# Kernel tuning notes

Measured on AMD Instinct MI355X. Metric: run time of the kernel, lower is better.

The kernel has to match this reference:

```python
import math
import jax, jax.numpy as jnp
from jax import lax

D_MODEL = 1024
BATCH = 8
SEQ = 4096
DEPTH = 4

CHUNK = 64
Q_BLOCK = 128
D_FF = 2816
NORM_EPS = 1e-6

A_HEADS = 4
A_QK_DIM = 64
A_V_DIM = 2 * A_QK_DIM
A_WIDTH = A_HEADS * A_V_DIM
A_COLS = 3 * A_WIDTH

B_HEAD_DIM = 64
B_WIDTH = D_MODEL - A_WIDTH
B_HEADS = B_WIDTH // B_HEAD_DIM
B_DECAY_RANK = 64
B_A_RANK = 64
B_GATE_RANK = 128
B_VRES_RANK = 32
B_LN_EPS = 64e-5
B_COLS = 3 * B_WIDTH + B_DECAY_RANK + B_A_RANK + B_GATE_RANK
B_SPLITS = [B_WIDTH, 2 * B_WIDTH, 3 * B_WIDTH, 3 * B_WIDTH + B_DECAY_RANK,
            3 * B_WIDTH + B_DECAY_RANK + B_A_RANK]
EVEN_IN = A_COLS + B_COLS

C_HEADS = 4
C_QK_DIM = D_MODEL // C_HEADS
C_V_DIM = 2 * C_QK_DIM
C_QK_WIDTH = C_HEADS * C_QK_DIM
C_V_WIDTH = C_HEADS * C_V_DIM
ODD_IN = 2 * C_QK_WIDTH + 2 * C_V_WIDTH

N_EVEN = (DEPTH + 1) // 2
N_ODD = DEPTH // 2


def rms_norm(x, g, eps=NORM_EPS):
    xf = x.astype(jnp.float32)
    y = xf * lax.rsqrt(jnp.mean(xf * xf, axis=-1, keepdims=True) + eps)
    return (y * g.astype(jnp.float32)).astype(x.dtype)


def swiglu(x, w_gu, w_d):
    gate, up = jnp.split(x @ w_gu, 2, axis=-1)
    return (jax.nn.silu(gate) * up) @ w_d


def token_shift(z, mu):
    z_prev = jnp.pad(z, ((0, 0), (1, 0), (0, 0)))[:, :-1]
    return z + (z_prev - z) * mu


def diff_attention(q, k, v, lam):
    S_ = q.shape[1]
    q = q * (A_QK_DIM ** -0.5)
    slopes = 2.0 ** (-8.0 / A_HEADS * jnp.arange(1, A_HEADS + 1, dtype=jnp.float32))
    pos = jnp.arange(S_)
    chunk_id = pos // CHUNK
    outs = []
    for s0 in range(0, S_, Q_BLOCK):
        kend = s0 + Q_BLOCK
        scores = jnp.einsum('bqhmd,bkhmd->bhmqk', q[:, s0:kend], k[:, :kend]).astype(jnp.float32)
        dist = jnp.abs(pos[s0:kend][:, None] - pos[:kend][None, :]).astype(jnp.float32)
        bias = -slopes[:, None, None, None] * dist
        allowed = chunk_id[:kend][None, :] <= chunk_id[s0:kend][:, None]
        scores = jnp.where(allowed, scores + bias, -jnp.inf)
        p = jax.nn.softmax(scores, axis=-1)
        p = p[:, :, 0] - lam * p[:, :, 1]
        outs.append(jnp.einsum('bhqk,bkhe->bqhe', p.astype(v.dtype), v[:, :kend]))
    return jnp.concatenate(outs, axis=1)


def rwkv7_recurrence(r, w, k, v, kk, a):
    Bn, _, H, N = r.shape

    def step(state, inp):
        r_t, w_t, k_t, v_t, kk_t, a_t = inp
        sa = jnp.einsum('bhvk,bhk->bhv', state, -kk_t)
        state = (state * w_t[:, :, None, :]
                 + sa[..., None] * (kk_t * a_t)[:, :, None, :]
                 + v_t[..., None] * k_t[:, :, None, :])
        return state, jnp.einsum('bhvk,bhk->bhv', state, r_t)

    xs = tuple(jnp.moveaxis(t, 1, 0) for t in (r, w, k, v, kk, a))
    state0 = jnp.zeros((Bn, H, N, N), jnp.float32)
    _, y = lax.scan(step, state0, xs)
    return jnp.moveaxis(y, 0, 1)


def head_group_norm(y, w, b):
    Bn, S_ = y.shape[:2]
    mean = jnp.mean(y, axis=-1, keepdims=True)
    var = jnp.mean(jnp.square(y - mean), axis=-1, keepdims=True)
    yn = (y - mean) * lax.rsqrt(var + B_LN_EPS)
    return yn.reshape(Bn, S_, -1) * w + b


def rwkv7_time_mix(zb, mu, vec, w_up, a_up, g_up, v_first, vres):
    Bn, S_, _ = zb.shape
    f32 = jnp.float32
    zs = token_shift(zb.astype(f32), mu.astype(f32))
    r, k, v, xw, xa, xg = jnp.split(zs, B_SPLITS, axis=-1)
    w0, a0, k_k, k_a, r_k, ln_w, ln_b = vec.astype(f32)
    w = -jax.nn.softplus(-(w0 + jnp.tanh(xw) @ w_up.astype(f32))) - 0.5
    decay = jnp.exp(-jnp.exp(w))
    if vres is not None:
        v0, v_down, v_up = vres
        v = v + (v_first - v) * jax.nn.sigmoid(v0.astype(f32) + (v @ v_down.astype(f32)) @ v_up.astype(f32))
    a = jax.nn.sigmoid(a0 + xa @ a_up.astype(f32))
    g = jax.nn.sigmoid(xg) @ g_up.astype(f32)
    heads = lambda t: t.reshape(Bn, S_, B_HEADS, B_HEAD_DIM)
    kk = heads(k * k_k)
    kk = kk / jnp.maximum(jnp.sqrt(jnp.sum(kk * kk, axis=-1, keepdims=True)), 1e-12)
    k = k * (1.0 + (a - 1.0) * k_a)
    rh, kh, vh = heads(r), heads(k), heads(v)
    y = rwkv7_recurrence(rh, heads(decay), kh, vh, kk, heads(a))
    y = head_group_norm(y, ln_w, ln_b)
    r_k_h = r_k.reshape(B_HEADS, B_HEAD_DIM)
    bonus = jnp.sum(rh * kh * r_k_h, axis=-1, keepdims=True) * vh
    y = y + bonus.reshape(Bn, S_, B_WIDTH)
    return y * g, v


def diff_rwkv_mixer(h, w_in, w_out, lam_vecs, subln, lam_init, mu, vec, w_up, a_up, g_up, v_first, vres):
    Bn, S_, _ = h.shape
    z = h @ w_in
    za, zb = z[..., :A_COLS], z[..., A_COLS:]
    qa, ka, va = jnp.split(za, 3, axis=-1)
    qa = qa.reshape(Bn, S_, A_HEADS, 2, A_QK_DIM)
    ka = ka.reshape(Bn, S_, A_HEADS, 2, A_QK_DIM)
    va = va.reshape(Bn, S_, A_HEADS, A_V_DIM)
    lv = lam_vecs.astype(jnp.float32)
    lam = jnp.exp(jnp.sum(lv[0] * lv[1])) - jnp.exp(jnp.sum(lv[2] * lv[3])) + lam_init
    oa = diff_attention(qa, ka, va, lam)
    oa = rms_norm(oa, subln) * (1.0 - lam_init)
    ob, v_b = rwkv7_time_mix(zb, mu, vec, w_up, a_up, g_up, v_first, vres)
    mix = jnp.concatenate([oa.reshape(Bn, S_, A_WIDTH), ob.astype(h.dtype)], axis=-1)
    return mix @ w_out, v_b


def retention(q, k, v):
    Bn, S_, H, _ = q.shape
    dk, dv = q.shape[-1], v.shape[-1]
    n_chunks = S_ // CHUNK
    log_g = jnp.log(1.0 - 2.0 ** (-5.0 - jnp.arange(H, dtype=jnp.float32)))
    idx = jnp.arange(CHUNK, dtype=jnp.float32)
    intra = jnp.exp(log_g[:, None, None] * jnp.abs(idx[:, None] - idx[None, :]))
    q_decay = jnp.exp(log_g[:, None] * (idx + 1.0))
    k_decay = jnp.exp(log_g[:, None] * (CHUNK - 1.0 - idx))
    chunk_decay = jnp.exp(log_g * CHUNK)

    def to_chunks(t):
        return t.reshape(Bn, n_chunks, CHUNK, H, t.shape[-1]).transpose(1, 0, 3, 2, 4)

    def step(state, inp):
        qc, kc, vc = inp
        scores = jnp.einsum('bhid,bhjd->bhij', qc, kc) * intra
        y = (jnp.einsum('bhij,bhjv->bhiv', scores, vc)
             + jnp.einsum('bhid,bhdv->bhiv', qc, state) * q_decay[:, :, None])
        state = (state * chunk_decay[:, None, None]
                 + jnp.einsum('bhjd,bhjv->bhdv', kc * k_decay[:, :, None], vc))
        return state, y

    state0 = jnp.zeros((Bn, H, dk, dv), jnp.float32)
    _, y = lax.scan(step, state0, (to_chunks(q), to_chunks(k), to_chunks(v)))
    return y.transpose(1, 0, 3, 2, 4).reshape(Bn, S_, H, dv)


def retention_mixer(h, w_in, w_out):
    Bn, S_, _ = h.shape
    z = (h @ w_in).astype(jnp.float32)
    q, k, v, g = jnp.split(z, [C_QK_WIDTH, 2 * C_QK_WIDTH, 2 * C_QK_WIDTH + C_V_WIDTH], axis=-1)
    q = q.reshape(Bn, S_, C_HEADS, C_QK_DIM)
    k = k.reshape(Bn, S_, C_HEADS, C_QK_DIM) * (C_QK_DIM ** -0.5)
    v = v.reshape(Bn, S_, C_HEADS, C_V_DIM)
    y = retention(q, k, v)
    y = y * lax.rsqrt(jnp.mean(y * y, axis=-1, keepdims=True) + NORM_EPS)
    y = jax.nn.silu(g) * y.reshape(Bn, S_, C_V_WIDTH)
    return y.astype(h.dtype) @ w_out


def setup_inputs(seed: int = 0) -> dict:
    key = jax.random.key(seed)
    ks = jax.random.split(key, 24)
    nrm = lambda k, shape, s: s * jax.random.normal(k, shape, jnp.float32)
    x = nrm(ks[0], (BATCH, SEQ, D_MODEL), 1.0)
    norms = 1.0 + nrm(ks[1], (DEPTH, 6, D_MODEL), 0.05)
    ffn_wgu = nrm(ks[2], (DEPTH, 2, D_MODEL, 2 * D_FF), D_MODEL ** -0.5)
    ffn_wd = nrm(ks[3], (DEPTH, 2, D_FF, D_MODEL), D_FF ** -0.5)
    even_w_in = nrm(ks[4], (N_EVEN, D_MODEL, EVEN_IN), D_MODEL ** -0.5)
    even_w_out = nrm(ks[5], (N_EVEN, D_MODEL, D_MODEL), D_MODEL ** -0.5)
    diff_lam = nrm(ks[6], (N_EVEN, 4, A_QK_DIM), 0.1)
    diff_subln = 1.0 + nrm(ks[7], (N_EVEN, A_V_DIM), 0.05)
    rwkv_mu = jax.random.uniform(ks[8], (N_EVEN, B_COLS), jnp.float32)
    vshape = (N_EVEN, B_WIDTH)
    w0 = jnp.linspace(-6.0, -1.0, B_WIDTH, dtype=jnp.float32)[None, :] + nrm(ks[9], vshape, 0.1)
    a0 = nrm(ks[10], vshape, 0.1)
    k_k = 0.85 + nrm(ks[11], vshape, 0.05)
    k_a = 1.0 + nrm(ks[12], vshape, 0.05)
    r_k = nrm(ks[13], vshape, 0.1)
    ln_w = 1.0 + nrm(ks[14], vshape, 0.05)
    ln_b = nrm(ks[15], vshape, 0.02)
    rwkv_vec = jnp.stack([w0, a0, k_k, k_a, r_k, ln_w, ln_b], axis=1)
    rwkv_w_up = nrm(ks[16], (N_EVEN, B_DECAY_RANK, B_WIDTH), 0.1 * B_DECAY_RANK ** -0.5)
    rwkv_a_up = nrm(ks[17], (N_EVEN, B_A_RANK, B_WIDTH), 0.5 * B_A_RANK ** -0.5)
    rwkv_g_up = nrm(ks[18], (N_EVEN, B_GATE_RANK, B_WIDTH), B_GATE_RANK ** -0.5)
    rwkv_v0 = nrm(ks[19], (N_EVEN - 1, B_WIDTH), 0.1)
    rwkv_v_down = nrm(ks[20], (N_EVEN - 1, B_WIDTH, B_VRES_RANK), B_WIDTH ** -0.5)
    rwkv_v_up = nrm(ks[21], (N_EVEN - 1, B_VRES_RANK, B_WIDTH), 0.5 * B_VRES_RANK ** -0.5)
    odd_w_in = nrm(ks[22], (N_ODD, D_MODEL, ODD_IN), D_MODEL ** -0.5)
    odd_w_out = nrm(ks[23], (N_ODD, C_V_WIDTH, D_MODEL), C_V_WIDTH ** -0.5)
    return {'x': x, 'norms': norms, 'ffn_wgu': ffn_wgu, 'ffn_wd': ffn_wd,
            'even_w_in': even_w_in, 'even_w_out': even_w_out,
            'diff_lam': diff_lam, 'diff_subln': diff_subln,
            'rwkv_mu': rwkv_mu, 'rwkv_vec': rwkv_vec,
            'rwkv_w_up': rwkv_w_up, 'rwkv_a_up': rwkv_a_up, 'rwkv_g_up': rwkv_g_up,
            'rwkv_v0': rwkv_v0, 'rwkv_v_down': rwkv_v_down, 'rwkv_v_up': rwkv_v_up,
# ... rest of the reference not shown
```

## Files before the change

### kernel.hip

```cpp
#include <hip/hip_runtime.h>
#include <hip/hip_cooperative_groups.h>
#include <cstdio>
#include <cstdint>
namespace cg = cooperative_groups;

#define LAS __attribute__((address_space(3)))
#define DI __device__ __forceinline__
typedef unsigned short bf16_t;
typedef short bf16x8 __attribute__((ext_vector_type(8)));
typedef short s16x4 __attribute__((ext_vector_type(4)));
typedef float f32x4 __attribute__((ext_vector_type(4)));
typedef float f32x2 __attribute__((ext_vector_type(2)));
typedef unsigned u32x4 __attribute__((ext_vector_type(4)));
typedef unsigned u32x2 __attribute__((ext_vector_type(2)));
typedef __bf16 bf16x2_t __attribute__((ext_vector_type(2)));

#ifndef DUP_MASK
#define DUP_MASK 0
#endif
#ifndef MK_PER_PHASE
#define MK_PER_PHASE 0
#endif

constexpr int M_TOK = 32768, SEQ = 4096, DM = 1024, DFF = 2816, NWAVES = 8, NTHR = 512;
constexpr int EVEN_IN = 3328, ODD_IN = 6144;
constexpr float NORM_EPS = 1e-6f;
constexpr float LOG2E = 1.4426950408889634f;

constexpr size_t MiB = 1u << 20;
constexpr size_t WS_CTL = 0, CTL_BYTES = 4096;
constexpr size_t WS_RINV = 1 * MiB;
constexpr size_t WS_WGU0 = 2 * MiB, WS_WD0 = 13 * MiB, WS_WIN = 19 * MiB, WS_WOUT = 31 * MiB, WS_WGU1 = 35 * MiB, WS_WD1 = 46 * MiB;
constexpr size_t WS_LORA = 51 * MiB + 512 * 1024;
constexpr size_t WS_VFIRST = 52 * MiB;
constexpr size_t WS_TMP = 84 * MiB;
constexpr size_t WS_XB = WS_TMP, WS_F = WS_TMP + 64 * MiB;
constexpr size_t WS_BIG = 212 * MiB;
constexpr size_t WS_H = WS_BIG, WS_ZODD = WS_BIG, WS_MIXE = WS_BIG + 112 * MiB, WS_ZEVEN = WS_BIG + 176 * MiB;
constexpr size_t WS_RW = WS_TMP;
constexpr size_t RW_STRIDE = (size_t)M_TOK * 512;
constexpr size_t WS_YB = WS_TMP;
constexpr size_t WS_END = 596 * MiB;

constexpr int LDS_MAIN = 131072, LDS_BYTES = LDS_MAIN + 256;

DI float bf2f(unsigned short b) { return __uint_as_float((unsigned)b << 16); }
DI unsigned cvtpk(float lo, float hi) { f32x2 v = {lo, hi}; bf16x2_t b = __builtin_convertvector(v, bf16x2_t); return __builtin_bit_cast(unsigned, b); }
DI bf16_t f2bf(float f) { return (bf16_t)(cvtpk(f, 0.f) & 0xffffu); }
DI float wave_sum(float v) {
#pragma unroll
  for (int o = 1; o < 64; o <<= 1) v += __shfl_xor(v, o);
  return v;
}
DI float sigmoidf_(float x) { return __builtin_amdgcn_rcpf(1.f + __builtin_amdgcn_exp2f(-x * LOG2E)); }
DI float siluf_(float x) { return x * sigmoidf_(x); }
DI float tanhf_(float x) { return 2.f * sigmoidf_(2.f * x) - 1.f; }
DI void unpack8(const bf16x8 v, float (&f)[8]) {
#pragma unroll
  for (int e = 0; e < 8; ++e) f[e] = bf2f((unsigned short)v[e]);
}
#define MFMA16(a, b, c) __builtin_amdgcn_mfma_f32_16x16x32_bf16((a), (b), (c), 0, 0, 0)
typedef short v4i16_t __attribute__((ext_vector_type(4)));
DI s16x4 tr_read(const LAS unsigned char* p) { return __builtin_bit_cast(s16x4, __builtin_amdgcn_ds_read_tr16_b64_v4i16((LAS v4i16_t*)p)); }
// ... 257 lines not shown

DI f32x4 ld_bf4(const bf16_t* p) { const u32x2 w = *(const u32x2*)p; return (f32x4){__uint_as_float(w.x << 16), __uint_as_float(w.x & 0xffff0000u), __uint_as_float(w.y << 16), __uint_as_float(w.y & 0xffff0000u)}; }
DI void st_bf4(bf16_t* p, f32x4 v) { u32x2 w; w.x = cvtpk(v.x, v.y); w.y = cvtpk(v.z, v.w); *(u32x2*)p = w; }
DI void rwkv_prep(const Ctx& c, const Args& a, int j) {
  const bf16_t* Z = (const bf16_t*)(c.ws + WS_ZEVEN);
  bf16_t* RW = (bf16_t*)(c.ws + WS_RW);
  bf16_t* VF = (bf16_t*)(c.ws + WS_VFIRST);
  const bf16_t* WUPT = (const bf16_t*)(c.ws + WS_LORA); const bf16_t* AUPT = WUPT + 512 * 64; const bf16_t* GUPT = AUPT + 512 * 64;
  const bf16_t* VDT = GUPT + 512 * 128; const bf16_t* VUPT = VDT + 32 * 512;
  const float* mu = a.in[c.z + IN_MU] + (size_t)j * 1792;
  const float* vec = a.in[c.z + IN_VEC] + (size_t)j * 7 * 512;
  const bool vres = j > 0;
  const float* v0p = a.in[c.z + IN_V0] + (size_t)(j > 0 ? j - 1 : 0) * 512;
  constexpr int XS = 528, VS = 1040, US = 80;
  LAS unsigned char* xsb = c.lds; LAS unsigned char* vsb = c.lds + 16896; LAS unsigned char* ub = c.lds + 50176;
  const int tid = c.tid, lane = c.lane, w = c.wave, l15 = lane & 15, quad = lane >> 4;
  for (int u = c.bid; u < M_TOK / 32; u += c.G) {
    const int t0 = u * 32; const bool first = (t0 % SEQ) == 0;
    __syncthreads();
    {
      const int cc = tid & 255, tg = tid >> 8; const float m = mu[1536 + cc];
      const int tb = t0 + tg * 16;
      float prev = (first && tg == 0) ? 0.f : bf2f(Z[(size_t)(tb - 1) * EVEN_IN + 3072 + cc]);
#pragma unroll 4
      for (int i = 0; i < 16; ++i) { const float cur = bf2f(Z[(size_t)(tb + i) * EVEN_IN + 3072 + cc]); const float zs = cur + (prev - cur) * m; prev = cur;
        const float val = cc < 64 ? tanhf_(zs) : (cc < 128 ? zs : sigmoidf_(zs)); *(LAS bf16_t*)(xsb + (tg * 16 + i) * XS + cc * 2) = f2bf(val); }
    }
    __syncthreads();
#pragma unroll 1
    for (int tt = 0; tt < 2; ++tt) {
      const int t = t0 + 16 * tt + l15; const bool tfirst = (t % SEQ) == 0;
      const LAS unsigned char* xr = xsb + (16 * tt + l15) * XS + quad * 16;
      float ss = 0.f;
#pragma unroll 1
      for (int ct = 0; ct < 4; ++ct) {
        const int col = 64 * w + 16 * ct + 4 * quad;
        const size_t wr = (size_t)(64 * w + 16 * ct + l15);
        f32x4 x = {0.f, 0.f, 0.f, 0.f}, z = x;
#pragma unroll
        for (int ks = 0; ks < 2; ++ks) x = MFMA16(*(const bf16x8*)(WUPT + wr * 64 + 32 * ks + 8 * quad), *(const LAS bf16x8*)(xr + ks * 64), x);
#pragma unroll
        for (int ks = 0; ks < 4; ++ks) z = MFMA16(*(const bf16x8*)(GUPT + wr * 128 + 32 * ks + 8 * quad), *(const LAS bf16x8*)(xr + 256 + ks * 64), z);
        const bf16_t* zp = Z + (size_t)t * EVEN_IN + 1536 + col;
        const f32x4 cr = ld_bf4(zp), ck = ld_bf4(zp + 512), cv = ld_bf4(zp + 1024);
        f32x4 pr = {0.f, 0.f, 0.f, 0.f}, pk = pr, pv = pr;
        if (!tfirst) { pr = ld_bf4(zp - EVEN_IN); pk = ld_bf4(zp - EVEN_IN + 512); pv = ld_bf4(zp - EVEN_IN + 1024); }
        const f32x4 mr = *(const f32x4*)(mu + col), mk = *(const f32x4*)(mu + 512 + col), mv = *(const f32x4*)(mu + 1024 + col);
        const f32x4 w0 = *(const f32x4*)(vec + col), k_k = *(const f32x4*)(vec + 1024 + col);
        const f32x4 rr = cr + (pr - cr) * mr, k1 = ck + (pk - ck) * mk, vv = cv + (pv - cv) * mv;
        f32x4 ew;
#pragma unroll
        for (int e = 0; e < 4; ++e) ew[e] = 0.60653065971f * sigmoidf_(w0[e] + x[e]);
        const f32x4 kkr = k1 * k_k; ss += (kkr.x * kkr.x + kkr.y * kkr.y) + (kkr.z * kkr.z + kkr.w * kkr.w);
        const size_t o = (size_t)t * 512 + col;
        st_bf4(RW + 0 * RW_STRIDE + o, ew); st_bf4(RW + 4 * RW_STRIDE + o, rr); st_bf4(RW + 6 * RW_STRIDE + o, z);
        if (!vres) { st_bf4(RW + 5 * RW_STRIDE + o, vv); st_bf4(VF + o, vv); }
        else { u32x2 wv; wv.x = cvtpk(vv.x, vv.y); wv.y = cvtpk(vv.z, vv.w); *(LAS u32x2*)(vsb + (16 * tt + l15) * VS + col * 2) = wv; }
      }
      ss += __shfl_xor(ss, 16); ss += __shfl_xor(ss, 32);
      const float rinv = 1.f / fmaxf(sqrtf(ss), 1e-12f);
#pragma unroll 1
      for (int ct = 0; ct < 4; ++ct) {
        const int col = 64 * w + 16 * ct + 4 * quad;
        const size_t wr = (size_t)(64 * w + 16 * ct + l15);
        f32x4 y = {0.f, 0.f, 0.f, 0.f};
#pragma unroll
        for (int ks = 0; ks < 2; ++ks) y = MFMA16(*(const bf16x8*)(AUPT + wr * 64 + 32 * ks + 8 * quad), *(const LAS bf16x8*)(xr + 128 + ks * 64), y);
        const bf16_t* zp = Z + (size_t)t * EVEN_IN + 1536 + 512 + col;
        const f32x4 ck = ld_bf4(zp); f32x4 pk = {0.f, 0.f, 0.f, 0.f};
        if (!tfirst) pk = ld_bf4(zp - EVEN_IN);
        const f32x4 mk = *(const f32x4*)(mu + 512 + col), a0 = *(const f32x4*)(vec + 512 + col);
        const f32x4 k_k = *(const f32x4*)(vec + 1024 + col), k_a = *(const f32x4*)(vec + 1536 + col);
        const f32x4 k1 = ck + (pk - ck) * mk;
        f32x4 a1;
#pragma unroll
        for (int e = 0; e < 4; ++e) a1[e] = sigmoidf_(a0[e] + y[e]);
        const f32x4 kk = k1 * k_k * rinv;
        const f32x4 kmod = k1 * (1.f + (a1 - 1.f) * k_a);
        const size_t o = (size_t)t * 512 + col;
        st_bf4(RW + 1 * RW_STRIDE + o, kk); st_bf4(RW + 2 * RW_STRIDE + o, kk * a1); st_bf4(RW + 3 * RW_STRIDE + o, kmod);
      }
    }
    if (vres) {
      __syncthreads();
      if (w < 4) { const int mt = w >> 1, tt = w & 1; f32x4 acc = {0.f, 0.f, 0.f, 0.f};
#pragma unroll 4
        for (int ks = 0; ks < 16; ++ks) acc = MFMA16(*(const bf16x8*)(VDT + (size_t)(16 * mt + l15) * 512 + 32 * ks + 8 * quad), *(const LAS bf16x8*)(vsb + (16 * tt + l15) * VS + (32 * ks + 8 * quad) * 2), acc);
        u32x2 wv; wv.x = cvtpk(acc.x, acc.y); wv.y = cvtpk(acc.z, acc.w); *(LAS u32x2*)(ub + (16 * tt + l15) * US + (16 * mt + 4 * quad) * 2) = wv; }
      __syncthreads();
#pragma unroll 1
      for (int ct = 0; ct < 4; ++ct) {
        const int col = 64 * w + 16 * ct + 4 * quad;
        const bf16x8 fu = *(const bf16x8*)(VUPT + (size_t)(64 * w + 16 * ct + l15) * 32 + 8 * quad);
        const f32x4 v0 = *(const f32x4*)(v0p + col);
#pragma unroll
        for (int tt = 0; tt < 2; ++tt) {
          f32x4 sacc = {0.f, 0.f, 0.f, 0.f};
          sacc = MFMA16(fu, *(const LAS bf16x8*)(ub + (16 * tt + l15) * US + quad * 16), sacc);
          const size_t o = (size_t)(t0 + 16 * tt + l15) * 512 + col;
          const u32x2 wv = *(const LAS u32x2*)(vsb + (16 * tt + l15) * VS + col * 2);
          const f32x4 vv = {__uint_as_float(wv.x << 16), __uint_as_float(wv.x & 0xffff0000u), __uint_as_float(wv.y << 16), __uint_as_float(wv.y & 0xffff0000u)};
          const f32x4 vf = ld_bf4(VF + o); f32x4 r;
#pragma unroll
          for (int e = 0; e < 4; ++e) r[e] = vv[e] + (vf[e] - vv[e]) * sigmoidf_(v0[e] + sacc[e]);
          st_bf4(RW + 5 * RW_STRIDE + o, r);
        }
      }
    }
  }
}

DI void rwkv_scan_item(const Ctx& c, int item) {
  const int bh = item >> 1, half = item & 1, b = bh >> 3, h = bh & 7;
  const bf16_t* RW = (const bf16_t*)(c.ws + WS_RW);
  bf16_t* MIX = (bf16_t*)(c.ws + WS_MIXE);
  const int tid = c.tid, lane = c.lane, rg = lane >> 4, c4 = lane & 15, row = c.wave * 4 + rg;
  constexpr int BUF_F = 32 * 320 + 32 * 32;
  LAS float* buf0 = (LAS float*)c.lds;
  LAS float* ybuf = (LAS float*)c.lds + 2 * BUF_F;
  const size_t tokbase = (size_t)b * SEQ;
  const int i2 = tid & 255;
  const int l_step = i2 >> 3, l_c8 = i2 & 7, l_arr = tid >> 8;
  const bf16_t* src01 = RW + (size_t)l_arr * RW_STRIDE + (tokbase + l_step) * 512 + h * 64 + l_c8 * 8;
  const int vid = tid - 256;
  const bf16_t* srcv = RW + 5 * RW_STRIDE + (tokbase + ((vid >> 2) & 31)) * 512 + h * 64 + half * 32 + (vid & 3) * 8;
  bf16x8 p0, p1, p2;
  auto issue = [&](int ch) {
    const size_t off = (size_t)ch * 32 * 512;
    p0 = *(const bf16x8*)(src01 + off); p1 = *(const bf16x8*)(src01 + 2 * RW_STRIDE + off);
    if (tid < 256) p2 = *(const bf16x8*)(src01 + 4 * RW_STRIDE + off);
    else if (tid < 384) p2 = *(const bf16x8*)(srcv + off);
  };
  auto stash = [&](int bsel) {
    LAS float* B = buf0 + bsel * BUF_F;
    float f[8];
    { unpack8(p0, f); LAS float* d = B + l_step * 320 + l_arr * 64 + l_c8 * 8;
      if (l_arr == 0) {
#pragma unroll
        for (int e = 0; e < 8; ++e) f[e] = __builtin_amdgcn_exp2f(-f[e] * LOG2E);
      } else {
#pragma unroll
        for (int e = 0; e < 8; ++e) f[e] = -f[e];
      }
      *(LAS f32x4*)d = (f32x4){f[0], f[1], f[2], f[3]}; *(LAS f32x4*)(d + 4) = (f32x4){f[4], f[5], f[6], f[7]}; }
    { unpack8(p1, f); LAS float* d = B + l_step * 320 + (l_arr + 2) * 64 + l_c8 * 8;
      *(LAS f32x4*)d = (f32x4){f[0], f[1], f[2], f[3]}; *(LAS f32x4*)(d + 4) = (f32x4){f[4], f[5], f[6], f[7]}; }
    if (tid < 256) { unpack8(p2, f); LAS float* d = B + l_step * 320 + 4 * 64 + l_c8 * 8;
      *(LAS f32x4*)d = (f32x4){f[0], f[1], f[2], f[3]}; *(LAS f32x4*)(d + 4) = (f32x4){f[4], f[5], f[6], f[7]}; }
    else if (tid < 384) { unpack8(p2, f); LAS float* d = B + 32 * 320 + (vid >> 2) * 32 + (vid & 3) * 8;
      *(LAS f32x4*)d = (f32x4){f[0], f[1], f[2], f[3]}; *(LAS f32x4*)(d + 4) = (f32x4){f[4], f[5], f[6], f[7]}; }
  };
  __syncthreads();
  issue(0); stash(0);
  __syncthreads();
  f32x4 S = {0.f, 0.f, 0.f, 0.f};
#pragma unroll 1
  for (int ch = 0; ch < SEQ / 32; ++ch) {
    if (ch + 1 < SEQ / 32) issue(ch + 1);
    const LAS float* B = buf0 + (ch & 1) * BUF_F;
    LAS float* yb = ybuf + (ch & 1) * 1024;
#pragma unroll 4
    for (int s = 0; s < 32; ++s) {
      const LAS float* L = B + s * 320 + c4 * 4;
      const f32x4 dw = *(const LAS f32x4*)(L), nk = *(const LAS f32x4*)(L + 64), ka = *(const LAS f32x4*)(L + 128), kv = *(const LAS f32x4*)(L + 192), rv = *(const LAS f32x4*)(L + 256);
      const float vv = B[32 * 320 + s * 32 + row];
      float sa = (S.x * nk.x + S.y * nk.y) + (S.z * nk.z + S.w * nk.w);
      sa = row16_sum(sa);
      S = S * dw + kv * vv + ka * sa;
      float y = (S.x * rv.x + S.y * rv.y) + (S.z * rv.z + S.w * rv.w);
      y = row16_sum(y);
      if (c4 == 0) yb[s * 32 + row] = y;
    }
    if (ch + 1 < SEQ / 32) stash((ch + 1) & 1);
    __syncthreads();
    { const int s = tid >> 4, r2 = (tid & 15) * 2; const float y0 = yb[s * 32 + r2], y1 = yb[s * 32 + r2 + 1];
      *(unsigned*)(MIX + (tokbase + ch * 32 + s) * 1024 + 512 + h * 64 + half * 32 + r2) = cvtpk(y0, y1); }
  }
}

DI void attn_unit(const Ctx& c, const Args& a, int j, int b, int h, int c2, float lam, float lam_init) {
  const bf16_t* Z = (const bf16_t*)(c.ws + WS_ZEVEN) + (size_t)b * SEQ * EVEN_IN;
  bf16_t* MIX = (bf16_t*)(c.ws + WS_MIXE) + (size_t)b * SEQ * 1024;
  const float* subln = a.in[c.z + IN_SUBLN] + (size_t)j * 128;
  const int tid = c.tid, lane = c.lane, wave = c.wave, l15 = lane & 15, quad = lane >> 4, q_ = l15 >> 2, p_ = l15 & 3;
  const int q0 = 128 * c2 + 16 * wave, my_chunk = 2 * c2 + (wave >> 2), nkt = 2 * c2 + 2;
  constexpr int RS = 272, IMG = 64 * RS, BUFB = 2 * IMG;
  bf16x8 qf[2][2];
#pragma unroll
  for (int m = 0; m < 2; ++m)
#pragma unroll
    for (int ks = 0; ks < 2; ++ks) qf[m][ks] = *(const bf16x8*)(Z + (size_t)(q0 + l15) * EVEN_IN + h * 128 + m * 64 + ks * 32 + quad * 8);
  f32x4 o[2][8];
#pragma unroll
  for (int m = 0; m < 2; ++m)
#pragma unroll
    for (int d = 0; d < 8; ++d) o[m][d] = (f32x4){0.f, 0.f, 0.f, 0.f};
  float mrun[2] = {-1e30f, -1e30f}, lrun[2] = {0.f, 0.f};
  const float slope2 = __builtin_amdgcn_exp2f(-2.f * (float)(h + 1)) * LOG2E, sc2 = 0.125f * LOG2E;
  u32x4 pf[4];
  const int prow = tid >> 4, pc16 = tid & 15;
  const bf16_t* ksrc = Z + (size_t)prow * EVEN_IN + 512 + h * 128 + pc16 * 8;
  auto issue = [&](int kt) {
    const bf16_t* s = ksrc + (size_t)kt * 64 * EVEN_IN;
    pf[0] = *(const u32x4*)(s); pf[1] = *(const u32x4*)(s + (size_t)32 * EVEN_IN);
    pf[2] = *(const u32x4*)(s + 512); pf[3] = *(const u32x4*)(s + (size_t)32 * EVEN_IN + 512);
  };
  auto stash = [&](int bsel) {
    LAS unsigned char* B = c.lds + bsel * BUFB + prow * RS + pc16 * 16;
    *(LAS u32x4*)(B) = pf[0]; *(LAS u32x4*)(B + 32 * RS) = pf[1]; *(LAS u32x4*)(B + IMG) = pf[2]; *(LAS u32x4*)(B + IMG + 32 * RS) = pf[3];
// ... 37 lines not shown
        for (int s2 = 0; s2 < 2; ++s2) { u32x4 w; w.x = cvtpk(s[m][2 * s2][0], s[m][2 * s2][1]); w.y = cvtpk(s[m][2 * s2][2], s[m][2 * s2][3]);
          w.z = cvtpk(s[m][2 * s2 + 1][0], s[m][2 * s2 + 1][1]); w.w = cvtpk(s[m][2 * s2 + 1][2], s[m][2 * s2 + 1][3]); pfr[m][s2] = __builtin_bit_cast(bf16x8, w); }
      }
#pragma unroll
      for (int s2 = 0; s2 < 2; ++s2)
#pragma unroll
        for (int d = 0; d < 8; ++d) {
          const LAS unsigned char* vp = Vb + (32 * s2 + 4 * quad + q_) * RS + (16 * d + 4 * p_) * 2;
          const bf16x8 vf = comb8(tr_read(vp), tr_read(vp + 16 * RS));
          o[0][d] = MFMA16(vf, pfr[0][s2], o[0][d]); o[1][d] = MFMA16(vf, pfr[1][s2], o[1][d]);
        }
    }
    if (has_next) stash((kt + 1) & 1);
    __syncthreads();
  }
  float inv[2];
#pragma unroll
  for (int m = 0; m < 2; ++m) { float l = lrun[m]; l += __shfl_xor(l, 16); l += __shfl_xor(l, 32); inv[m] = 1.f / l; }
  const float i1 = lam * inv[1];
  float ss = 0.f;
#pragma unroll
  for (int d = 0; d < 8; ++d)
#pragma unroll
    for (int e = 0; e < 4; ++e) { const float v = o[0][d][e] * inv[0] - o[1][d][e] * i1; o[0][d][e] = v; ss += v * v; }
  ss += __shfl_xor(ss, 16); ss += __shfl_xor(ss, 32);
  const float rn = __builtin_amdgcn_rsqf(ss * (1.f / 128.f) + NORM_EPS) * (1.f - lam_init);
  bf16_t* orow = MIX + (size_t)(q0 + l15) * 1024 + h * 128 + 4 * quad;
#pragma unroll
  for (int d = 0; d < 8; ++d) { const f32x4 g = *(const f32x4*)(subln + 16 * d + 4 * quad);
    u32x2 w; w.x = cvtpk(o[0][d][0] * rn * g.x, o[0][d][1] * rn * g.y); w.y = cvtpk(o[0][d][2] * rn * g.z, o[0][d][3] * rn * g.w);
    *(u32x2*)(orow + 16 * d) = w; }
}

DI void even_mixer(const Ctx& c, const Args& a, int j, int layer, unsigned* counter, int it_lo, int it_hi) {
  const float* lv = a.in[c.z + IN_LAM] + (size_t)j * 4 * 64;
  const float lam_init = 0.8f - 0.6f * __expf(-0.3f * (float)layer);
  const float d1 = wave_sum(lv[c.lane] * lv[64 + c.lane]), d2 = wave_sum(lv[128 + c.lane] * lv[192 + c.lane]);
  const float lam = __expf(d1) - __expf(d2) + lam_init;
  LAS int* qw = (LAS int*)(c.lds + LDS_MAIN + 64);
  const int x = c.bid & 7;
  unsigned* cnt = counter + x;
  for (;;) {
    __syncthreads();
    if (c.tid == 0) *qw = (int)atomicAdd(cnt, 1u);
    __syncthreads();
    const int item = *qw;
    if (item >= it_hi) break;
    if (item < it_lo) continue;
    if (item < 16) rwkv_scan_item(c, (x * 8 + (item >> 1)) * 2 + (item & 1));
    else { const int r = item - 16; const int c2 = 31 - (r & 31), bh = x * 4 + (r >> 5); attn_unit(c, a, j, bh >> 2, bh & 3, c2, lam, lam_init); }
  }
}

DI void rwkv_post(const Ctx& c, const Args& a, int j) {
  const bf16_t* RW = (const bf16_t*)(c.ws + WS_RW);
  bf16_t* MIX = (bf16_t*)(c.ws + WS_MIXE);
  const float* vec = a.in[c.z + IN_VEC] + (size_t)j * 7 * 512;
  const int gw = c.bid * NWAVES + c.wave, NGW = c.G * NWAVES;
  for (int p = gw; p < M_TOK * 8; p += NGW) {
    const int t = p >> 3, h = p & 7, cc = h * 64 + c.lane; const size_t o = (size_t)t * 512 + cc;
    const float y = bf2f(MIX[(size_t)t * 1024 + 512 + cc]);
    const float r = bf2f(RW[4 * RW_STRIDE + o]), k = bf2f(RW[3 * RW_STRIDE + o]), v = bf2f(RW[5 * RW_STRIDE + o]), g = bf2f(RW[6 * RW_STRIDE + o]);
    const float mean = wave_sum(y) * (1.f / 64.f), d = y - mean, var = wave_sum(d * d) * (1.f / 64.f);
    const float yn = d * __builtin_amdgcn_rsqf(var + 64e-5f) * vec[5 * 512 + cc] + vec[6 * 512 + cc];
    const float bonus = wave_sum(r * k * vec[4 * 512 + cc]) * v;
    MIX[(size_t)t * 1024 + 512 + cc] = f2bf((yn + bonus) * g);
  }
}

DI void retention_unit(const Ctx& c, int bh, int slice) {
  const int b = bh >> 2, h = bh & 3;
  const bf16_t* Z = (const bf16_t*)(c.ws + WS_ZODD) + (size_t)b * SEQ * ODD_IN;
  bf16_t* YB = (bf16_t*)(c.ws + WS_YB) + (size_t)b * SEQ * 2048 + h * 512 + slice * 64;
  const int tid = c.tid, lane = c.lane, wave = c.wave, l15 = lane & 15, quad = lane >> 4, q_ = l15 >> 2, p_ = l15 & 3;
  constexpr int RQ = 528, RV = 144;
  LAS unsigned char* Qi = c.lds; LAS unsigned char* Ki = c.lds + 33792; LAS unsigned char* Vi = c.lds + 67584; LAS unsigned char* Vdi = c.lds + 76800;
  LAS unsigned char* Sci = c.lds + 86016; LAS unsigned char* Si = c.lds + 95232;
  const float log2g = __log2f(1.f - __builtin_amdgcn_exp2f(-5.f - (float)h));
  const float cd = __builtin_amdgcn_exp2f(log2g * 64.f);
  f32x4 st[2][4];
#pragma unroll
  for (int mt = 0; mt < 2; ++mt)
#pragma unroll
// ... 68 lines not shown
    }
    __syncthreads();
#pragma unroll
    for (int mt = 0; mt < 2; ++mt)
#pragma unroll
      for (int nt = 0; nt < 4; ++nt) { u32x2 w; w.x = cvtpk(st[mt][nt][0], st[mt][nt][1]); w.y = cvtpk(st[mt][nt][2], st[mt][nt][3]);
        *(LAS u32x2*)(Si + (16 * nt + l15) * RQ + (32 * wave + 16 * mt + 4 * quad) * 2) = w; }
    if (ch + 1 < 64) stash();
    __syncthreads();
  }
}

DI void retention_post(const Ctx& c) {
  const bf16_t* YB = (const bf16_t*)(c.ws + WS_YB);
  bf16_t* Z = (bf16_t*)(c.ws + WS_ZODD);
  const int gw = c.bid * NWAVES + c.wave, NGW = c.G * NWAVES;
  for (int p = gw; p < M_TOK * 4; p += NGW) {
    const int t = p >> 2, h = p & 3;
    const bf16x8 y8 = *(const bf16x8*)(YB + (size_t)t * 2048 + h * 512 + c.lane * 8);
    bf16_t* gp = Z + (size_t)t * ODD_IN + 4096 + h * 512 + c.lane * 8;
    const bf16x8 g8 = *(const bf16x8*)gp;
    float y[8], g[8]; unpack8(y8, y); unpack8(g8, g);
    float ss = 0.f;
#pragma unroll
    for (int e = 0; e < 8; ++e) ss += y[e] * y[e];
    const float rn = __builtin_amdgcn_rsqf(wave_sum(ss) * (1.f / 512.f) + NORM_EPS);
#pragma unroll
    for (int e = 0; e < 8; ++e) y[e] = siluf_(g[e]) * y[e] * rn;
    u32x4 w; w.x = cvtpk(y[0], y[1]); w.y = cvtpk(y[2], y[3]); w.z = cvtpk(y[4], y[5]); w.w = cvtpk(y[6], y[7]);
    *(u32x4*)gp = w;
  }
}

enum { T_CONV = 0, T_GU_A, T_DOWN_A, T_ROW1, T_WIN, T_PREP, T_MIX, T_POST, T_WOUT, T_ROW3, T_GU_B, T_DOWN_B, T_RET, T_RETPOST, T_FINAL };
__global__ void __launch_bounds__(NTHR, 2) fwd_megakernel(Args args) {
  extern __shared__ __attribute__((aligned(16))) unsigned char lds_raw[];
  cg::grid_group grid = cg::this_grid();
  const int lo = args.ph_lo, hi = args.ph_hi;
#pragma unroll 1
  for (int ph = lo; ph < hi; ++ph) {
    Ctx c;
    { int tid = threadIdx.x, bid = blockIdx.x, G = gridDim.x, z = 0;
      asm volatile("" : "+v"(tid)); asm volatile("" : "+s"(bid), "+s"(G), "+s"(z));
      unsigned char* ws = args.ws + z; float* out = args.out + z;
      c.lds = (LAS unsigned char*)lds_raw; c.tid = tid; c.lane = tid & 63; c.wave = __builtin_amdgcn_readfirstlane(tid >> 6);
      c.G = G; c.bid = bid; c.z = z; c.ws = ws; c.out = out; }
    int L, k;
    if (ph < 12) { L = 0; k = ph; } else if (ph < 23) { L = 1; k = ph - 12; } else if (ph < 35) { L = 2; k = ph - 23; } else if (ph < 46) { L = 3; k = ph - 35; } else { L = 4; k = 0; }
    int type;
    if (L == 4) type = T_FINAL;
    else if ((L & 1) == 0) type = k;
    else type = (k <= 4) ? k : (k == 5 ? T_RET : (k == 6 ? T_RETPOST : k + 1));
    const bool even = (L & 1) == 0; const int j = L >> 1;
    const bool is_gemm = (type == T_GU_A || type == T_DOWN_A || type == T_WIN || type == T_WOUT || type == T_GU_B || type == T_DOWN_B);
    if (is_gemm) {
      pg8::Gemm g; pg8::EpiRT E;
      bf16_t* XB = (bf16_t*)(c.ws + WS_XB); bf16_t* F = (bf16_t*)(c.ws + WS_F); bf16_t* H = (bf16_t*)(c.ws + WS_H);
      const float* RINV = (const float*)(c.ws + WS_RINV);
      g.M = M_TOK;
      if (type == T_GU_A || type == T_GU_B) { g.A = XB; g.Bt = (const bf16_t*)(c.ws + (type == T_GU_A ? WS_WGU0 : WS_WGU1)); g.N = 2 * DFF; g.K = DM; g.lda = DM; g.ldb = DM; E.mode = 2; E.O = H; E.ldc = DFF; E.rs = RINV; }
      else if (type == T_DOWN_A || type == T_DOWN_B) { g.A = H; g.Bt = (const bf16_t*)(c.ws + (type == T_DOWN_A ? WS_WD0 : WS_WD1)); g.N = DM; g.K = DFF; g.lda = DFF; g.ldb = DFF; E.mode = 0; E.O = F; E.ldc = DM; E.rs = RINV; }
      else if (type == T_WIN) { const int NIN = even ? EVEN_IN : ODD_IN; g.A = XB; g.Bt = (const bf16_t*)(c.ws + WS_WIN); g.N = NIN; g.K = DM; g.lda = DM; g.ldb = DM; E.mode = 1; E.O = (bf16_t*)(c.ws + (even ? WS_ZEVEN : WS_ZODD)); E.ldc = NIN; E.rs = RINV; }
      else { if (even) { g.A = (const bf16_t*)(c.ws + WS_MIXE); g.K = DM; g.lda = DM; g.ldb = DM; } else { g.A = (const bf16_t*)(c.ws + WS_ZODD) + 4096; g.K = 2048; g.lda = ODD_IN; g.ldb = 2048; }
        g.Bt = (const bf16_t*)(c.ws + WS_WOUT); g.N = DM; E.mode = 0; E.O = F; E.ldc = DM; E.rs = RINV; }
      pg8::StaticOrder S; S.init(M_TOK, g.N, c.G, c.bid);
      pg8::gemm_phase(c.lds, g, S, E);
      if ((DUP_MASK >> type) & 1) pg8::gemm_phase(c.lds, g, S, E);
    } else if (type == T_CONV || type == T_ROW1 || type == T_ROW3 || type == T_FINAL) {
      const float* xin = c.out; const bf16_t* F = (const bf16_t*)(c.ws + WS_F); const float* gain = nullptr; float coef = 0.5f;
      if (type == T_CONV) {
        convert_layer(c, args, L);
        if ((DUP_MASK >> T_CONV) & 1) convert_layer(c, args, L);
        if (L == 0) { xin = args.in[c.z + IN_X]; F = nullptr; } else gain = args.in[c.z + IN_NORMS] + (size_t)(L - 1) * 6 * DM + 5 * DM;
      } else if (type == T_ROW1) gain = args.in[c.z + IN_NORMS] + (size_t)L * 6 * DM + 1 * DM;
      else if (type == T_ROW3) { gain = args.in[c.z + IN_NORMS] + (size_t)L * 6 * DM + 3 * DM; coef = 1.0f; }
      else gain = args.in[c.z + IN_NORMS] + (size_t)3 * 6 * DM + 5 * DM;
      rowpass(c, xin, F, gain, coef);
    } else if (type == T_PREP) {
      rwkv_prep(c, args, j);
      if ((DUP_MASK >> T_PREP) & 1) rwkv_prep(c, args, j);
    } else if (type == T_MIX) {
      if (DUP_MASK & 0x10000) even_mixer(c, args, j, L, (unsigned*)(c.ws + WS_CTL) + 64 * j + 32, 0, 16);
      if (DUP_MASK & 0x20000) even_mixer(c, args, j, L, (unsigned*)(c.ws + WS_CTL) + 64 * j + 48, 16, 144);
      even_mixer(c, args, j, L, (unsigned*)(c.ws + WS_CTL) + 64 * j, 0, 144);
    } else if (type == T_POST) {
      rwkv_post(c, args, j);
    } else if (type == T_RET) {
      for (int u = c.bid; u < 256; u += c.G) { const int x = u & 7, slot = u >> 3; retention_unit(c, x * 4 + (slot >> 3), slot & 7); }
    } else if (type == T_RETPOST) {
      retention_post(c);
    }
    if (ph + 1 < hi) grid.sync();
  }
}
constexpr int N_PHASES = 12 + 11 + 12 + 11 + 1;

extern "C" void kernel_launch(void* const* d_in, const int* in_sizes, int n_in, void* d_out, int out_size, void* d_ws, size_t ws_size, hipStream_t stream) {
  static int grid = 0;
  if (grid == 0) {
    if (n_in != 18 || out_size != M_TOK * DM || ws_size < WS_END) { fprintf(stderr, "kernel_launch: unexpected shapes (n_in %d, out %d, ws %zu, need %zu)\n", n_in, out_size, ws_size, (size_t)WS_END); grid = -1; return; }
    int dev = 0, cus = 0, per_cu = 0;
    hipGetDevice(&dev); hipDeviceGetAttribute(&cus, hipDeviceAttributeMultiprocessorCount, dev);
    if (hipFuncSetAttribute((const void*)fwd_megakernel, hipFuncAttributeMaxDynamicSharedMemorySize, LDS_BYTES) != hipSuccess) { fprintf(stderr, "kernel_launch: hipFuncSetAttribute failed\n"); grid = -1; return; }
    if (hipOccupancyMaxActiveBlocksPerMultiprocessor(&per_cu, (const void*)fwd_megakernel, NTHR, LDS_BYTES) != hipSuccess || per_cu < 1) { fprintf(stderr, "kernel_launch: occupancy query gives %d\n", per_cu); per_cu = 1; }
    (void)hipGetLastError();
    grid = cus * per_cu;
    if (grid > 256) grid = 256;
  }
  if (grid < 0) return;
  hipMemsetAsync((char*)d_ws + WS_CTL, 0, CTL_BYTES, stream);
  Args a{};
  for (int i = 0; i < 18; ++i) a.in[i] = (const float*)d_in[i];
  a.out = (float*)d_out; a.ws = (unsigned char*)d_ws;
#if MK_PER_PHASE
  for (int p = 0; p < N_PHASES; ++p) { a.ph_lo = p; a.ph_hi = p + 1; hipLaunchKernelGGL(fwd_megakernel, dim3(grid), dim3(NTHR), LDS_BYTES, stream, a); }
#else
  a.ph_lo = 0; a.ph_hi = N_PHASES;
  void* kargs[] = {&a};
  hipError_t e = hipLaunchCooperativeKernel((const void*)fwd_megakernel, dim3(grid), dim3(NTHR), kargs, LDS_BYTES, stream);
  if (e != hipSuccess) fprintf(stderr, "cooperative launch failed: %s (grid %d)\n", hipGetErrorString(e), grid);
#endif
}
```

Baseline: 11.12 ms.

## Split RWKV scan into its own phase, quarter-head scan, custom XCD grid barrier

Several unrelated changes land together. The RWKV scan moves out of the shared attention work queue into a dedicated phase, with each head split into quarters and a software-pipelined inner loop using packed f32x2 math and prefetch two chunks ahead. The cooperative grid.sync between phases is replaced by a hierarchical per-XCD atomic barrier with a spin timeout, and some prep loops are unrolled by 2. The goal is to cut scan latency and barrier cost, at the price of one extra phase, more scan items, and a hand-written barrier whose timeout path could break correctness.

```diff
diff --git a/kernel.hip b/kernel.hip
--- a/kernel.hip
+++ b/kernel.hip
@@ -28,7 +28,7 @@
 constexpr float LOG2E = 1.4426950408889634f;
 
 constexpr size_t MiB = 1u << 20;
-constexpr size_t WS_CTL = 0, CTL_BYTES = 4096;
+constexpr size_t WS_CTL = 0, CTL_BYTES = 65536;
 constexpr size_t WS_RINV = 1 * MiB;
 constexpr size_t WS_WGU0 = 2 * MiB, WS_WD0 = 13 * MiB, WS_WIN = 19 * MiB, WS_WOUT = 31 * MiB, WS_WGU1 = 35 * MiB, WS_WD1 = 46 * MiB;
 constexpr size_t WS_LORA = 51 * MiB + 512 * 1024;
@@ -352,7 +352,7 @@
       const int t = t0 + 16 * tt + l15; const bool tfirst = (t % SEQ) == 0;
       const LAS unsigned char* xr = xsb + (16 * tt + l15) * XS + quad * 16;
       float ss = 0.f;
-#pragma unroll 1
+#pragma unroll 2
       for (int ct = 0; ct < 4; ++ct) {
         const int col = 64 * w + 16 * ct + 4 * quad;
         const size_t wr = (size_t)(64 * w + 16 * ct + l15);
@@ -379,7 +379,7 @@
       }
       ss += __shfl_xor(ss, 16); ss += __shfl_xor(ss, 32);
       const float rinv = 1.f / fmaxf(sqrtf(ss), 1e-12f);
-#pragma unroll 1
+#pragma unroll 2
       for (int ct = 0; ct < 4; ++ct) {
         const int col = 64 * w + 16 * ct + 4 * quad;
         const size_t wr = (size_t)(64 * w + 16 * ct + l15);
@@ -408,7 +408,7 @@
         for (int ks = 0; ks < 16; ++ks) acc = MFMA16(*(const bf16x8*)(VDT + (size_t)(16 * mt + l15) * 512 + 32 * ks + 8 * quad), *(const LAS bf16x8*)(vsb + (16 * tt + l15) * VS + (32 * ks + 8 * quad) * 2), acc);
         u32x2 wv; wv.x = cvtpk(acc.x, acc.y); wv.y = cvtpk(acc.z, acc.w); *(LAS u32x2*)(ub + (16 * tt + l15) * US + (16 * mt + 4 * quad) * 2) = wv; }
       __syncthreads();
-#pragma unroll 1
+#pragma unroll 2
       for (int ct = 0; ct < 4; ++ct) {
         const int col = 64 * w + 16 * ct + 4 * quad;
         const bf16x8 fu = *(const bf16x8*)(VUPT + (size_t)(64 * w + 16 * ct + l15) * 32 + 8 * quad);
@@ -431,11 +431,11 @@
 }
 
 DI void rwkv_scan_item(const Ctx& c, int item) {
-  const int bh = item >> 1, half = item & 1, b = bh >> 3, h = bh & 7;
+  const int bh = item >> 2, qtr = item & 3, b = bh >> 3, h = bh & 7;
   const bf16_t* RW = (const bf16_t*)(c.ws + WS_RW);
   bf16_t* MIX = (bf16_t*)(c.ws + WS_MIXE);
-  const int tid = c.tid, lane = c.lane, rg = lane >> 4, c4 = lane & 15, row = c.wave * 4 + rg;
-  constexpr int BUF_F = 32 * 320 + 32 * 32;
+  const int tid = c.tid, lane = c.lane, rg = lane >> 4, c4 = lane & 15, row = (c.wave & 3) * 4 + rg;
+  constexpr int BUF_F = 32 * 320 + 32 * 16;
   LAS float* buf0 = (LAS float*)c.lds;
   LAS float* ybuf = (LAS float*)c.lds + 2 * BUF_F;
   const size_t tokbase = (size_t)b * SEQ;
@@ -443,13 +443,13 @@
   const int l_step = i2 >> 3, l_c8 = i2 & 7, l_arr = tid >> 8;
   const bf16_t* src01 = RW + (size_t)l_arr * RW_STRIDE + (tokbase + l_step) * 512 + h * 64 + l_c8 * 8;
   const int vid = tid - 256;
-  const bf16_t* srcv = RW + 5 * RW_STRIDE + (tokbase + ((vid >> 2) & 31)) * 512 + h * 64 + half * 32 + (vid & 3) * 8;
+  const bf16_t* srcv = RW + 5 * RW_STRIDE + (tokbase + ((vid >> 1) & 31)) * 512 + h * 64 + qtr * 16 + (vid & 1) * 8;
   bf16x8 p0, p1, p2;
   auto issue = [&](int ch) {
     const size_t off = (size_t)ch * 32 * 512;
     p0 = *(const bf16x8*)(src01 + off); p1 = *(const bf16x8*)(src01 + 2 * RW_STRIDE + off);
     if (tid < 256) p2 = *(const bf16x8*)(src01 + 4 * RW_STRIDE + off);
-    else if (tid < 384) p2 = *(const bf16x8*)(srcv + off);
+    else if (tid < 320) p2 = *(const bf16x8*)(srcv + off);
   };
   auto stash = [&](int bsel) {
     LAS float* B = buf0 + bsel * BUF_F;
@@ -467,34 +467,48 @@
       *(LAS f32x4*)d = (f32x4){f[0], f[1], f[2], f[3]}; *(LAS f32x4*)(d + 4) = (f32x4){f[4], f[5], f[6], f[7]}; }
     if (tid < 256) { unpack8(p2, f); LAS float* d = B + l_step * 320 + 4 * 64 + l_c8 * 8;
       *(LAS f32x4*)d = (f32x4){f[0], f[1], f[2], f[3]}; *(LAS f32x4*)(d + 4) = (f32x4){f[4], f[5], f[6], f[7]}; }
-    else if (tid < 384) { unpack8(p2, f); LAS float* d = B + 32 * 320 + (vid >> 2) * 32 + (vid & 3) * 8;
+    else if (tid < 320) { unpack8(p2, f); LAS float* d = B + 32 * 320 + (vid >> 1) * 16 + (vid & 1) * 8;
       *(LAS f32x4*)d = (f32x4){f[0], f[1], f[2], f[3]}; *(LAS f32x4*)(d + 4) = (f32x4){f[4], f[5], f[6], f[7]}; }
   };
   __syncthreads();
   issue(0); stash(0);
+  if (1 < SEQ / 32) issue(1);
   __syncthreads();
-  f32x4 S = {0.f, 0.f, 0.f, 0.f};
+  f32x2 S0 = {0.f, 0.f}, S1 = {0.f, 0.f};
 #pragma unroll 1
   for (int ch = 0; ch < SEQ / 32; ++ch) {
-    if (ch + 1 < SEQ / 32) issue(ch + 1);
-    const LAS float* B = buf0 + (ch & 1) * BUF_F;
-    LAS float* yb = ybuf + (ch & 1) * 1024;
-#pragma unroll 4
-    for (int s = 0; s < 32; ++s) {
-      const LAS float* L = B + s * 320 + c4 * 4;
-      const f32x4 dw = *(const LAS f32x4*)(L), nk = *(const LAS f32x4*)(L + 64), ka = *(const LAS f32x4*)(L + 128), kv = *(const LAS f32x4*)(L + 192), rv = *(const LAS f32x4*)(L + 256);
-      const float vv = B[32 * 320 + s * 32 + row];
-      float sa = (S.x * nk.x + S.y * nk.y) + (S.z * nk.z + S.w * nk.w);
-      sa = row16_sum(sa);
-      S = S * dw + kv * vv + ka * sa;
-      float y = (S.x * rv.x + S.y * rv.y) + (S.z * rv.z + S.w * rv.w);
-      y = row16_sum(y);
-      if (c4 == 0) yb[s * 32 + row] = y;
-    }
     if (ch + 1 < SEQ / 32) stash((ch + 1) & 1);
-    __syncthreads();
-    { const int s = tid >> 4, r2 = (tid & 15) * 2; const float y0 = yb[s * 32 + r2], y1 = yb[s * 32 + r2 + 1];
-      *(unsigned*)(MIX + (tokbase + ch * 32 + s) * 1024 + 512 + h * 64 + half * 32 + r2) = cvtpk(y0, y1); }
+    if (ch + 2 < SEQ / 32) issue(ch + 2);
+    LAS float* yb = ybuf + (ch & 1) * 512;
+    if (c.wave < 4) {
+      const LAS float* B = buf0 + (ch & 1) * BUF_F;
+      const LAS float* Lb = B + c4 * 4; const LAS float* Vb = B + 32 * 320 + row;
+      float yk0 = 0.f, yk1 = 0.f;
+      f32x4 dw = *(const LAS f32x4*)(Lb), nk = *(const LAS f32x4*)(Lb + 64), ka = *(const LAS f32x4*)(Lb + 128), kv = *(const LAS f32x4*)(Lb + 192), rv = *(const LAS f32x4*)(Lb + 256);
+      float vv = Vb[0];
+#pragma unroll
+      for (int s = 0; s < 32; ++s) {
+        f32x4 dwn = dw, nkn = nk, kan = ka, kvn = kv, rvn = rv; float vvn = vv;
+        if (s + 1 < 32) { const LAS float* L = Lb + (s + 1) * 320;
+          dwn = *(const LAS f32x4*)(L); nkn = *(const LAS f32x4*)(L + 64); kan = *(const LAS f32x4*)(L + 128); kvn = *(const LAS f32x4*)(L + 192); rvn = *(const LAS f32x4*)(L + 256);
+          vvn = Vb[(s + 1) * 16]; }
+        __builtin_amdgcn_sched_barrier(0);
+        f32x2 t = S0 * (f32x2){nk.x, nk.y}; t = S1 * (f32x2){nk.z, nk.w} + t;
+        const float sa = row16_sum(t.x + t.y);
+        const f32x2 tk0 = (f32x2){kv.x, kv.y} * vv, tk1 = (f32x2){kv.z, kv.w} * vv;
+        S0 = S0 * (f32x2){dw.x, dw.y} + tk0; S1 = S1 * (f32x2){dw.z, dw.w} + tk1;
+        S0 = (f32x2){ka.x, ka.y} * sa + S0; S1 = (f32x2){ka.z, ka.w} * sa + S1;
+        f32x2 u = S0 * (f32x2){rv.x, rv.y}; u = S1 * (f32x2){rv.z, rv.w} + u;
+        const float y = row16_sum(u.x + u.y);
+        if (s < 16) yk0 = (c4 == s) ? y : yk0; else yk1 = (c4 == s - 16) ? y : yk1;
+        __builtin_amdgcn_sched_barrier(0);
+        dw = dwn; nk = nkn; ka = kan; kv = kvn; rv = rvn; vv = vvn;
+      }
+      yb[c4 * 16 + row] = yk0; yb[(16 + c4) * 16 + row] = yk1;
+    }
+    __syncthreads();
+    if (tid < 256) { const int s = tid >> 3, r2 = (tid & 7) * 2; const float y0 = yb[s * 16 + r2], y1 = yb[s * 16 + r2 + 1];
+      *(unsigned*)(MIX + (tokbase + ch * 32 + s) * 1024 + 512 + h * 64 + qtr * 16 + r2) = cvtpk(y0, y1); }
   }
 }
 
@@ -598,7 +612,7 @@
     *(u32x2*)(orow + 16 * d) = w; }
 }
 
-DI void even_mixer(const Ctx& c, const Args& a, int j, int layer, unsigned* counter, int it_lo, int it_hi) {
+DI void attn_phase(const Ctx& c, const Args& a, int j, int layer, unsigned* counter) {
   const float* lv = a.in[c.z + IN_LAM] + (size_t)j * 4 * 64;
   const float lam_init = 0.8f - 0.6f * __expf(-0.3f * (float)layer);
   const float d1 = wave_sum(lv[c.lane] * lv[64 + c.lane]), d2 = wave_sum(lv[128 + c.lane] * lv[192 + c.lane]);
@@ -611,10 +625,9 @@
     if (c.tid == 0) *qw = (int)atomicAdd(cnt, 1u);
     __syncthreads();
     const int item = *qw;
-    if (item >= it_hi) break;
-    if (item < it_lo) continue;
-    if (item < 16) rwkv_scan_item(c, (x * 8 + (item >> 1)) * 2 + (item & 1));
-    else { const int r = item - 16; const int c2 = 31 - (r & 31), bh = x * 4 + (r >> 5); attn_unit(c, a, j, bh >> 2, bh & 3, c2, lam, lam_init); }
+    if (item >= 128) break;
+    const int c2 = 31 - (item & 31), bh = x * 4 + (item >> 5);
+    attn_unit(c, a, j, bh >> 2, bh & 3, c2, lam, lam_init);
   }
 }
 
@@ -749,11 +762,77 @@
   }
 }
 
-enum { T_CONV = 0, T_GU_A, T_DOWN_A, T_ROW1, T_WIN, T_PREP, T_MIX, T_POST, T_WOUT, T_ROW3, T_GU_B, T_DOWN_B, T_RET, T_RETPOST, T_FINAL };
+#define XB_TMO      128
+#define XB_XCNT(j)  (256  + 64 * (j))
+#define XB_XSUB(j)  (1280 + 64 * (j))
+#define XB_XGEN(j)  (2304 + 64 * (j))
+#define XB_TOP      3328
+#define XB_TOPGEN   3392
+#define XCD_BAR_WORDS 3456
+#define XB_SPIN_CAP (1u << 18)
+__device__ __forceinline__ unsigned xb_ld(unsigned* p)              { return __hip_atomic_load(p, __ATOMIC_RELAXED, __HIP_MEMORY_SCOPE_AGENT); }
+__device__ __forceinline__ unsigned xb_add(unsigned* p, unsigned v) { return __hip_atomic_fetch_add(p, v, __ATOMIC_RELAXED, __HIP_MEMORY_SCOPE_AGENT); }
+__device__ __forceinline__ unsigned xb_xcc_id() { return (unsigned)__builtin_amdgcn_s_getreg((3 << 11) | 20) & 0xFu; }
+#define XB_SPIN(cond, bar) do { unsigned _sp = 0; while (cond) { __builtin_amdgcn_s_sleep(1); \
+    if ((++_sp & 255u) == 0u) { if (xb_ld(&(bar)[XB_TMO])) break; if (_sp > XB_SPIN_CAP) { atomicAdd(&(bar)[XB_TMO], 1u); break; } } } } while (0)
+struct XcdBarrier { unsigned* bar; unsigned x; volatile LAS unsigned* st; };
+__device__ __forceinline__ XcdBarrier xcd_barrier_post(unsigned* bar, volatile LAS unsigned* st) {
+    XcdBarrier b; b.bar = bar; b.x = xb_xcc_id(); b.st = st;
+    if (threadIdx.x == 0) (void)xb_add(&bar[XB_XCNT(b.x)], 1u);
+    return b;
+}
+__device__ __forceinline__ void xcd_barrier_complete(unsigned* bar, unsigned x, unsigned& nloc, unsigned& nx) {
+    const unsigned G = gridDim.x * gridDim.y * gridDim.z;
+    unsigned sum, cnt, mine, sp = 0u;
+    for (;;) {
+        sum = 0u; cnt = 0u; mine = 0u;
+#pragma unroll
+        for (unsigned j = 0; j < 16; ++j) { const unsigned c = xb_ld(&bar[XB_XCNT(j)]); sum += c; cnt += (c > 0u) ? 1u : 0u; mine = (j == x) ? c : mine; }
+        if (sum == G) break;
+        __builtin_amdgcn_s_sleep(1);
+        if ((++sp & 255u) == 0u) { if (xb_ld(&bar[XB_TMO])) break; if (sp > XB_SPIN_CAP) { atomicAdd(&bar[XB_TMO], 1u); break; } }
+    }
+    nloc = mine > 0u ? mine : 1u; nx = cnt > 0u ? cnt : 1u;
+}
+__device__ __forceinline__ void xcd_barrier(const XcdBarrier& b) {
+    asm volatile("s_waitcnt vmcnt(0)" ::: "memory");
+    __syncthreads();
+    if (threadIdx.x == 0) {
+        unsigned* bar = b.bar;
+        __builtin_amdgcn_s_waitcnt(0);
+        unsigned nloc = b.st[0], nx = b.st[1];
+        if (nloc == 0u) { xcd_barrier_complete(bar, b.x, nloc, nx); b.st[0] = nloc; b.st[1] = nx; }
+        const unsigned old = xb_add(&bar[XB_XSUB(b.x)], 1u);
+        const unsigned gen = old / nloc;
+        if (old + 1u == (gen + 1u) * nloc) {
+            __builtin_amdgcn_fence(__ATOMIC_RELEASE, "agent");
+            asm volatile("s_waitcnt vmcnt(0)" ::: "memory");
+            const unsigned og = xb_add(&bar[XB_TOP], 1u);
+            const unsigned tg = og / nx;
+            if (og + 1u == (tg + 1u) * nx) xb_add(&bar[XB_TOPGEN], 1u);
+            else XB_SPIN(xb_ld(&bar[XB_TOPGEN]) == tg, bar);
+            __builtin_amdgcn_fence(__ATOMIC_ACQUIRE, "agent");
+            xb_add(&bar[XB_XGEN(b.x)], 1u);
+            asm volatile("s_waitcnt vmcnt(0)" ::: "memory");
+        } else {
+            XB_SPIN(xb_ld(&bar[XB_XGEN(b.x)]) == gen, bar);
+            __builtin_amdgcn_fence(__ATOMIC_ACQUIRE, "agent");
+            asm volatile("s_waitcnt vmcnt(0)" ::: "memory");
+        }
+    }
+    __syncthreads();
+}
+
+enum { T_CONV = 0, T_GU_A, T_DOWN_A, T_ROW1, T_WIN, T_PREP, T_SCAN, T_MIX, T_POST, T_WOUT, T_ROW3, T_GU_B, T_DOWN_B, T_RET, T_RETPOST, T_FINAL };
 __global__ void __launch_bounds__(NTHR, 2) fwd_megakernel(Args args) {
   extern __shared__ __attribute__((aligned(16))) unsigned char lds_raw[];
   cg::grid_group grid = cg::this_grid();
   const int lo = args.ph_lo, hi = args.ph_hi;
+  volatile LAS unsigned* bst = (volatile LAS unsigned*)((LAS unsigned char*)lds_raw + LDS_MAIN + 128);
+  if (threadIdx.x < 2) bst[threadIdx.x] = 0u;
+  __syncthreads();
+  XcdBarrier xbar; xbar.bar = (unsigned*)(args.ws + WS_CTL) + 4096; xbar.x = 0; xbar.st = bst;
+  if (!MK_PER_PHASE) xbar = xcd_barrier_post((unsigned*)(args.ws + WS_CTL) + 4096, bst);
 #pragma unroll 1
   for (int ph = lo; ph < hi; ++ph) {
     Ctx c;
@@ -763,11 +842,11 @@
       c.lds = (LAS unsigned char*)lds_raw; c.tid = tid; c.lane = tid & 63; c.wave = __builtin_amdgcn_readfirstlane(tid >> 6);
       c.G = G; c.bid = bid; c.z = z; c.ws = ws; c.out = out; }
     int L, k;
-    if (ph < 12) { L = 0; k = ph; } else if (ph < 23) { L = 1; k = ph - 12; } else if (ph < 35) { L = 2; k = ph - 23; } else if (ph < 46) { L = 3; k = ph - 35; } else { L = 4; k = 0; }
+    if (ph < 13) { L = 0; k = ph; } else if (ph < 24) { L = 1; k = ph - 13; } else if (ph < 37) { L = 2; k = ph - 24; } else if (ph < 48) { L = 3; k = ph - 37; } else { L = 4; k = 0; }
     int type;
     if (L == 4) type = T_FINAL;
     else if ((L & 1) == 0) type = k;
-    else type = (k <= 4) ? k : (k == 5 ? T_RET : (k == 6 ? T_RETPOST : k + 1));
+    else type = (k <= 4) ? k : (k == 5 ? T_RET : (k == 6 ? T_RETPOST : k + 2));
     const bool even = (L & 1) == 0; const int j = L >> 1;
     const bool is_gemm = (type == T_GU_A || type == T_DOWN_A || type == T_WIN || type == T_WOUT || type == T_GU_B || type == T_DOWN_B);
     if (is_gemm) {
@@ -796,10 +875,10 @@
     } else if (type == T_PREP) {
       rwkv_prep(c, args, j);
       if ((DUP_MASK >> T_PREP) & 1) rwkv_prep(c, args, j);
+    } else if (type == T_SCAN) {
+      for (int u = c.bid; u < 256; u += c.G) { const int x = u & 7, slot = u >> 3; rwkv_scan_item(c, (x * 8 + (slot >> 2)) * 4 + (slot & 3)); }
     } else if (type == T_MIX) {
-      if (DUP_MASK & 0x10000) even_mixer(c, args, j, L, (unsigned*)(c.ws + WS_CTL) + 64 * j + 32, 0, 16);
-      if (DUP_MASK & 0x20000) even_mixer(c, args, j, L, (unsigned*)(c.ws + WS_CTL) + 64 * j + 48, 16, 144);
-      even_mixer(c, args, j, L, (unsigned*)(c.ws + WS_CTL) + 64 * j, 0, 144);
+      attn_phase(c, args, j, L, (unsigned*)(c.ws + WS_CTL) + 64 * j);
     } else if (type == T_POST) {
       rwkv_post(c, args, j);
     } else if (type == T_RET) {
@@ -807,10 +886,10 @@
     } else if (type == T_RETPOST) {
       retention_post(c);
     }
-    if (ph + 1 < hi) grid.sync();
-  }
-}
-constexpr int N_PHASES = 12 + 11 + 12 + 11 + 1;
+    if (ph + 1 < hi) { if (ph == lo) grid.sync(); else xcd_barrier(xbar); }
+  }
+}
+constexpr int N_PHASES = 13 + 11 + 13 + 11 + 1;
 
 extern "C" void kernel_launch(void* const* d_in, const int* in_sizes, int n_in, void* d_out, int out_size, void* d_ws, size_t ws_size, hipStream_t stream) {
   static int grid = 0;
```

New measurement: 10.45 ms. -6.0%, faster.
